# Performance work log

Hardware: AMD Instinct MI355X
Metric: run time of the kernel (lower is better)

## Reference

```python
"""Hybrid interleaved streaming-encoder trunk (DEPTH layers).

Layer i uses token mixer (i mod 3):
  0 = differential attention (two softmax maps per head, learned lambda, chunk-causal block mask, NoPE)
  1 = forgetting attention (FoX: softmax logits + cumulative log forget gate, per-frame causal, QK-norm, output gate)
  2 = gated DeltaNet (short causal conv on q/k/v, per-head decay, chunked gated delta rule)
Every mixer is followed by a dense SwiGLU channel mixer. Pre-RMSNorm before every
sub-layer, plain residual adds, one final RMSNorm.

Input  x: (BATCH, SEQ, D_MODEL) float32.   Output: (BATCH, SEQ, D_MODEL).
"""
import math
import jax
import jax.numpy as jnp
from jax import lax

D_MODEL = 2048
BATCH = 1
SEQ = 8192
DEPTH = 4

CHUNK = 64
Q_BLOCK = 128
N_MIXERS = 3
EPS = 1e-6
D_FF = ((8 * D_MODEL) // 3 + 255) // 256 * 256

A_HEADS = D_MODEL // 256
A_HEAD_DIM = 128
A_V_DIM = 2 * A_HEAD_DIM
A_QK = 2 * A_HEADS * A_HEAD_DIM
A_OUT = A_HEADS * A_V_DIM
A_IN = 2 * A_QK + A_OUT

B_HEADS = D_MODEL // 128
B_HEAD_DIM = 128
B_W = B_HEADS * B_HEAD_DIM
B_IN = 4 * B_W + B_HEADS

C_QK_HEADS = D_MODEL // 128
C_V_HEADS = 2 * C_QK_HEADS
C_HEAD_DIM = 128
C_QK = C_QK_HEADS * C_HEAD_DIM
C_VW = C_V_HEADS * C_HEAD_DIM
C_CONV = 4
C_IN = 2 * C_QK + 2 * C_VW + 2 * C_V_HEADS

N_A = (DEPTH + 2) // 3
N_B = (DEPTH + 1) // 3
N_C = DEPTH // 3


def rms_norm(x, w):
    xf = x.astype(jnp.float32)
    y = xf * lax.rsqrt(jnp.mean(xf * xf, axis=-1, keepdims=True) + EPS)
    return (y * w.astype(jnp.float32)).astype(x.dtype)


def l2_normalize(x):
    xf = x.astype(jnp.float32)
    return xf * lax.rsqrt(jnp.sum(xf * xf, axis=-1, keepdims=True) + EPS)


def to_query_blocks(t):
    b, s = t.shape[:2]
    t = t.reshape((b, s // Q_BLOCK, Q_BLOCK) + t.shape[2:])
    return jnp.moveaxis(t, 1, 0)


def from_query_blocks(t):
    t = jnp.moveaxis(t, 0, 1)
    return t.reshape((t.shape[0], -1) + t.shape[3:])


def diff_lambda_init(layer_idx):
    return 0.8 - 0.6 * math.exp(-0.3 * layer_idx)


def differential_attention(xn, w_in, w_out, lam_q1, lam_k1, lam_q2, lam_k2, sub_norm, lambda_init):
    b, s, _ = xn.shape
    q, k, v = jnp.split(xn @ w_in, [A_QK, 2 * A_QK], axis=-1)
    q = q.reshape(b, s, 2, A_HEADS, A_HEAD_DIM)
    k = k.reshape(b, s, 2, A_HEADS, A_HEAD_DIM)
    v = v.reshape(b, s, A_HEADS, A_V_DIM)
    f32 = jnp.float32
    lam = (jnp.exp(jnp.sum((lam_q1 * lam_k1).astype(f32)))
           - jnp.exp(jnp.sum((lam_q2 * lam_k2).astype(f32))) + lambda_init)
    scale = A_HEAD_DIM ** -0.5
    k_chunk = jnp.arange(s) // CHUNK

    def block(args):
        qb, qpos = args
        sc = jnp.einsum('bqmhd,bkmhd->bmhqk', qb, k, preferred_element_type=f32) * scale
        visible = k_chunk[None, :] <= (qpos // CHUNK)[:, None]
        p = jax.nn.softmax(jnp.where(visible, sc, -jnp.inf), axis=-1)
        a = p[:, 0] - lam * p[:, 1]
        return jnp.einsum('bhqk,bkhe->bqhe', a.astype(v.dtype), v)

    qpos = jnp.arange(s).reshape(-1, Q_BLOCK)
    o = from_query_blocks(lax.map(block, (to_query_blocks(q), qpos)))
    o = rms_norm(o, sub_norm) * (1.0 - lambda_init)
    return o.reshape(b, s, A_OUT) @ w_out


def forgetting_attention(xn, w_in, w_out, forget_bias, q_norm, k_norm):
    b, s, _ = xn.shape
    f32 = jnp.float32
    q, k, v, gate, f_logit = jnp.split(xn @ w_in, [B_W, 2 * B_W, 3 * B_W, 4 * B_W], axis=-1)
    q = rms_norm(q.reshape(b, s, B_HEADS, B_HEAD_DIM), q_norm)
    k = rms_norm(k.reshape(b, s, B_HEADS, B_HEAD_DIM), k_norm)
    v = v.reshape(b, s, B_HEADS, B_HEAD_DIM)
    log_f = jax.nn.log_sigmoid((f_logit + forget_bias).astype(f32))
    cum = jnp.cumsum(log_f, axis=1)
    cum_k = jnp.transpose(cum, (0, 2, 1))
    scale = B_HEAD_DIM ** -0.5
    kpos = jnp.arange(s)

    def block(args):
        qb, cq, qpos = args
        sc = jnp.einsum('bqhd,bkhd->bhqk', qb, k, preferred_element_type=f32) * scale
        sc = sc + jnp.transpose(cq, (0, 2, 1))[..., :, None] - cum_k[..., None, :]
        visible = kpos[None, :] <= qpos[:, None]
        p = jax.nn.softmax(jnp.where(visible, sc, -jnp.inf), axis=-1)
        return jnp.einsum('bhqk,bkhd->bqhd', p.astype(v.dtype), v)

    qpos = jnp.arange(s).reshape(-1, Q_BLOCK)
    o = from_query_blocks(lax.map(block, (to_query_blocks(q), to_query_blocks(cum), qpos)))
    o = o.reshape(b, s, B_W) * jax.nn.sigmoid(gate)
    return o @ w_out


def causal_depthwise_conv(x, w):
    kw = w.shape[0]
    s = x.shape[1]
    xp = jnp.pad(x, ((0, 0), (kw - 1, 0), (0, 0)))
    return sum(xp[:, j:j + s, :] * w[j] for j in range(kw))


def chunked_gated_delta_rule(q, k, v, g, beta):
    b, s, h, dk = q.shape
    dv = v.shape[-1]
    n = s // CHUNK
    out_dtype = v.dtype
    f32 = jnp.float32

    def chunks(t):
        t = jnp.moveaxis(t.astype(f32), 2, 1)
        return t.reshape((b, h, n, CHUNK) + t.shape[3:])

    q, k, v, g, beta = chunks(q), chunks(k), chunks(v), chunks(g), chunks(beta)
    gc = jnp.cumsum(g, axis=-1)
    causal = jnp.tril(jnp.ones((CHUNK, CHUNK), dtype=bool))
    strict = jnp.tril(jnp.ones((CHUNK, CHUNK), dtype=bool), -1)
    decay = jnp.exp(jnp.where(causal, gc[..., :, None] - gc[..., None, :], -jnp.inf))
    kb = k * beta[..., None]
    lower = jnp.where(strict, jnp.einsum('bhnid,bhnjd->bhnij', kb, k) * decay, 0.0)
    tmat = lower + jnp.eye(CHUNK, dtype=f32)
    rhs = jnp.concatenate([v * beta[..., None], kb * jnp.exp(gc)[..., None]], axis=-1)
    sol = lax.linalg.triangular_solve(tmat, rhs, left_side=True, lower=True, unit_diagonal=True)
    u, w = sol[..., :dv], sol[..., dv:]
    intra = jnp.where(causal, jnp.einsum('bhnid,bhnjd->bhnij', q, k) * decay, 0.0)
    g_last = gc[..., -1]
    q_dec = q * jnp.exp(gc)[..., None]
    k_dec = k * jnp.exp(g_last[..., None] - gc)[..., None]
    xs = (jnp.moveaxis(q_dec, 2, 0), jnp.moveaxis(k_dec, 2, 0), jnp.moveaxis(u, 2, 0),
          jnp.moveaxis(w, 2, 0), jnp.moveaxis(intra, 2, 0), jnp.moveaxis(g_last, 2, 0))

    def step(state, inp):
        qd, kd, ui, wi, ai, gl = inp
        v_new = ui - jnp.einsum('bhcd,bhde->bhce', wi, state)
        o = jnp.einsum('bhcd,bhde->bhce', qd, state) + jnp.einsum('bhij,bhje->bhie', ai, v_new)
        state = state * jnp.exp(gl)[..., None, None] + jnp.einsum('bhcd,bhce->bhde', kd, v_new)
        return state, o

    state0 = jnp.zeros((b, h, dk, dv), dtype=f32)
    _, o = lax.scan(step, state0, xs)
    o = jnp.moveaxis(o, 0, 2).reshape(b, h, s, dv)
    return jnp.moveaxis(o, 1, 2).astype(out_dtype)


def gated_deltanet(xn, w_in, w_out, conv_w, a_log, dt_bias, out_norm):
    b, s, _ = xn.shape
    f32 = jnp.float32
    qkv, z, beta_logit, a = jnp.split(
        xn @ w_in, [2 * C_QK + C_VW, 2 * C_QK + 2 * C_VW, 2 * C_QK + 2 * C_VW + C_V_HEADS], axis=-1)
    qkv = jax.nn.silu(causal_depthwise_conv(qkv, conv_w))
    q, k, v = jnp.split(qkv, [C_QK, 2 * C_QK], axis=-1)
    rep = C_V_HEADS // C_QK_HEADS
    q = jnp.repeat(l2_normalize(q.reshape(b, s, C_QK_HEADS, C_HEAD_DIM)), rep, axis=2) * (C_HEAD_DIM ** -0.5)
    k = jnp.repeat(l2_normalize(k.reshape(b, s, C_QK_HEADS, C_HEAD_DIM)), rep, axis=2)
    v = v.reshape(b, s, C_V_HEADS, C_HEAD_DIM)
    beta = jax.nn.sigmoid(beta_logit.astype(f32))
    g = -jnp.exp(a_log.astype(f32)) * jax.nn.softplus((a + dt_bias).astype(f32))
    o = chunked_gated_delta_rule(q, k, v, g, beta)
    o = rms_norm(o, out_norm) * jax.nn.silu(z.reshape(b, s, C_V_HEADS, C_HEAD_DIM))
    return o.reshape(b, s, C_VW) @ w_out


def swiglu(xn, w_gate, w_up, w_down):
    return (jax.nn.silu(xn @ w_gate) * (xn @ w_up)) @ w_down


def setup_inputs(seed: int = 0) -> dict:
    key = jax.random.key(seed)
    ks = jax.random.split(key, 32)
    f32 = jnp.float32

    def nrm(i, shape, scale):
        return jax.random.normal(ks[i], shape, f32) * scale

    def gain(i, shape):
        return 1.0 + 0.05 * jax.random.normal(ks[i], shape, f32)

    dt = jnp.exp(jax.random.uniform(ks[25], (N_C, C_V_HEADS), f32, math.log(1e-3), math.log(1e-1)))
    dt_bias = dt + jnp.log(-jnp.expm1(-dt))
    a_log = jnp.log(jax.random.uniform(ks[26], (N_C, C_V_HEADS), f32, 1.0, 16.0))
    forget_bias = jax.random.uniform(ks[27], (N_B, B_HEADS), f32, 1.0, 4.0)
    return {
        'x': nrm(0, (BATCH, SEQ, D_MODEL), 1.0),
        'mix_norm': gain(1, (DEPTH, D_MODEL)),
        'ffn_norm': gain(2, (DEPTH, D_MODEL)),
        'final_norm': gain(3, (D_MODEL,)),
        'a_w_in': nrm(4, (N_A, D_MODEL, A_IN), D_MODEL ** -0.5),
        'a_w_out': nrm(5, (N_A, A_OUT, D_MODEL), A_OUT ** -0.5),
        'a_lam_q1': nrm(6, (N_A, A_HEAD_DIM), 0.1),
        'a_lam_k1': nrm(7, (N_A, A_HEAD_DIM), 0.1),
        'a_lam_q2': nrm(8, (N_A, A_HEAD_DIM), 0.1),
        'a_lam_k2': nrm(9, (N_A, A_HEAD_DIM), 0.1),
        'a_sub_norm': gain(10, (N_A, A_V_DIM)),
        'b_w_in': nrm(11, (N_B, D_MODEL, B_IN), D_MODEL ** -0.5),
        'b_w_out': nrm(12, (N_B, B_W, D_MODEL), B_W ** -0.5),
        'b_forget_bias': forget_bias,
        'b_q_norm': gain(13, (N_B, B_HEAD_DIM)),
        'b_k_norm': gain(14, (N_B, B_HEAD_DIM)),
        'c_w_in': nrm(15, (N_C, D_MODEL, C_IN), D_MODEL ** -0.5),
        'c_w_out': nrm(16, (N_C, C_VW, D_MODEL), C_VW ** -0.5),
        'c_conv_w': nrm(17, (N_C, C_CONV, 2 * C_QK + C_VW), C_CONV ** -0.5),
        'c_a_log': a_log,
        'c_dt_bias': dt_bias,
        'c_out_norm': gain(18, (N_C, C_HEAD_DIM)),
        'ffn_w_gate': nrm(19, (DEPTH, D_MODEL, D_FF), D_MODEL ** -0.5),
        'ffn_w_up': nrm(20, (DEPTH, D_MODEL, D_FF), D_MODEL ** -0.5),
        'ffn_w_down': nrm(21, (DEPTH, D_FF, D_MODEL), D_FF ** -0.5),
    }


def reference(x, mix_norm, ffn_norm, final_norm, a_w_in, a_w_out, a_lam_q1, a_lam_k1, a_lam_q2, a_lam_k2,
              a_sub_norm, b_w_in, b_w_out, b_forget_bias, b_q_norm, b_k_norm, c_w_in, c_w_out, c_conv_w,
              c_a_log, c_dt_bias, c_out_norm, ffn_w_gate, ffn_w_up, ffn_w_down):
    h = x
    for i in range(DEPTH):
        slot = i // N_MIXERS
        xn = rms_norm(h, mix_norm[i])
        if i % N_MIXERS == 0:
            mixed = differential_attention(xn, a_w_in[slot], a_w_out[slot], a_lam_q1[slot], a_lam_k1[slot],
                                           a_lam_q2[slot], a_lam_k2[slot], a_sub_norm[slot], diff_lambda_init(i))
        elif i % N_MIXERS == 1:
            mixed = forgetting_attention(xn, b_w_in[slot], b_w_out[slot], b_forget_bias[slot],
                                         b_q_norm[slot], b_k_norm[slot])
        else:
            mixed = gated_deltanet(xn, c_w_in[slot], c_w_out[slot], c_conv_w[slot], c_a_log[slot],
                                   c_dt_bias[slot], c_out_norm[slot])
        h = h + mixed.astype(h.dtype)
        h = h + swiglu(rms_norm(h, ffn_norm[i]), ffn_w_gate[i], ffn_w_up[i], ffn_w_down[i]).astype(h.dtype)
    return rms_norm(h, final_norm)
```

## Files before the change

kernel.hip:

```cpp
#include <hip/hip_runtime.h>
#include <hip/hip_cooperative_groups.h>
#include <cstdio>
#include <cstdint>
#include <cmath>
namespace cg = cooperative_groups;
__device__ __forceinline__ int lane_asm() { int l; asm volatile("v_mbcnt_lo_u32_b32 %0, -1, 0\n\tv_mbcnt_hi_u32_b32 %0, -1, %0" : "=v"(l)); return l; }
__device__ __forceinline__ int tidw(int wv) { return wv * 64 + lane_asm(); }
__device__ __forceinline__ size_t opq(size_t v) { asm volatile("" : "+s"(v)); return v; }
__device__ __forceinline__ float shx(float v, int o) { return __builtin_bit_cast(float, __builtin_amdgcn_ds_bpermute((lane_asm() ^ o) << 2, __builtin_bit_cast(int, v))); }
__device__ __forceinline__ float shup(float v, int o) { const int l = lane_asm(); return __builtin_bit_cast(float, __builtin_amdgcn_ds_bpermute((l >= o ? l - o : l) << 2, __builtin_bit_cast(int, v))); }
__device__ __forceinline__ int opq_i(int v) { asm volatile("" : "+s"(v)); return v; }
namespace pg8 {
#define PG8_LAS __attribute__((address_space(3)))
typedef unsigned short bf16_t;
typedef short bf16x8 __attribute__((ext_vector_type(8)));
typedef float f32x4 __attribute__((ext_vector_type(4)));
typedef unsigned u32x4 __attribute__((ext_vector_type(4)));
constexpr int BM = 256, BK = 64, HALF = 128, HTB = HALF * BK * 2  , STAGE_BYTES = 8 * HTB, NXCD = 8, WGM = 8;

__host__ __device__ __forceinline__ int lds_byte(int r, int c) { const int st = (r >> 4) * 2 + (c >> 5), rr = r & 15, cc = c & 31, ob = rr * 64 + cc * 2; return st * 1024 + (ob ^ (((ob >> 9) & 1) << 5)); }
__host__ __device__ __forceinline__ void stage_rc(int b, int& R, int& C) { const int st = b / 1024, sb = b % 1024, swz = sb ^ (((sb >> 9) & 1) << 5); R = (st >> 1) * 16 + swz / 64; C = (st & 1) * 32 + (swz % 64) / 2; }
__host__ __device__ __forceinline__ int perm32(int rho) { const int n = rho >> 4, i = rho & 15; return 8 * (i >> 2) + 4 * n + (i & 3); }

struct Unit { int pm, pn, ks; };
struct Gemm { const bf16_t* A; const bf16_t* Bt; int M, N, K; int kt; };

struct StaticOrder {
    int nM, nN, nwg, G, c;
    __host__ __device__ void init(int M, int N, int G_, int c_) { nM = M / BM; nN = N / BM; nwg = nM * nN; G = G_; c = c_; }
    __host__ __device__ bool next(int i, Unit& u) const {
        const long L = (long)i * G + c; if (L >= nwg) return false;
        int wgid = (int)L; { const int q = nwg / NXCD, r = nwg % NXCD, xcd = wgid % NXCD, off = wgid / NXCD; wgid = (xcd < r ? xcd * (q + 1) : r * (q + 1) + (xcd - r) * q) + off; }
        const int nig = WGM * nN, gid = wgid / nig, fm = gid * WGM, gsz = (nM - fm) < WGM ? (nM - fm) : WGM;
        u.pm = fm + ((wgid % nig) % gsz); u.pn = (wgid % nig) / gsz; u.ks = 0; return true;
    }
    __device__ __forceinline__ void a_ready(const Unit&) const {}
    __device__ __forceinline__ void done(const Unit&) const {}
};
struct SplitKOrder {
    int nunits, G, c, SK, pn;
    __host__ __device__ void init(int M, int SK_, int pn_, int G_, int c_) { nunits = (M / BM) * SK_; G = G_; c = c_; SK = SK_; pn = pn_; }
    __host__ __device__ bool next(int i, Unit& u) const { const int L = i * G + c; if (L >= nunits) return false; u.pm = L / SK; u.ks = L % SK; u.pn = pn; return true; }
    __device__ __forceinline__ void a_ready(const Unit&) const {}
    __device__ __forceinline__ void done(const Unit&) const {}
};


__device__ __forceinline__ unsigned cvt_pk_bf16(float lo, float hi) { unsigned r; asm volatile("v_cvt_pk_bf16_f32 %0, %1, %2" : "=v"(r) : "v"(lo), "v"(hi)); return r; }
typedef unsigned u32x2v __attribute__((ext_vector_type(2)));
typedef __bf16 bf16x2v_t __attribute__((ext_vector_type(2))); typedef float f32x2v_t __attribute__((ext_vector_type(2)));
__device__ __forceinline__ unsigned cvtpk2(float lo, float hi) { f32x2v_t v = {lo, hi}; bf16x2v_t b = __builtin_convertvector(v, bf16x2v_t); return __builtin_bit_cast(unsigned, b); }
struct EpiStore {
    static constexpr bool PERM = true, AFTER_DRAIN = false;
    bf16_t* O0; int ld0; bf16_t* O1; int ld1; int split;
    float* XF; int ldx; int xsplit;
    int qcols; float qscale;
    __device__ __forceinline__ void operator()(const f32x4 (&acc)[2][2][4][2], const Unit& u, int wr, int wc, int fr, int fq) const {
        const int row0 = u.pm * BM + wr * 64 + fr; int colt = u.pn * BM;
        if (colt >= xsplit) {
#pragma unroll
            for (int ai = 0; ai < 2; ++ai)
#pragma unroll
                for (int m = 0; m < 4; ++m) { const size_t row = (size_t)(row0 + ai * HALF + m * 16);
#pragma unroll
                    for (int n = 0; n < 2; ++n) { const int c = wc * 32 + 8 * fq + 4 * n; if (c < ldx) *(f32x4*)(XF + row * ldx + c) = acc[ai][0][m][n]; } }
            return;
        }
        const float sc = (colt < qcols) ? qscale : 1.f;
        bf16_t* base = O0; int ld = ld0; if (colt >= split) { base = O1; ld = ld1; colt -= split; }
        const int col0 = colt + wc * 32 + 8 * fq;
#pragma unroll
        for (int ai = 0; ai < 2; ++ai)
#pragma unroll
            for (int m = 0; m < 4; ++m) { bf16_t* rowp = base + (size_t)(row0 + ai * HALF + m * 16) * ld + col0;
#pragma unroll
                for (int bj = 0; bj < 2; ++bj) { const f32x4 v0 = acc[ai][bj][m][0] * sc, v1 = acc[ai][bj][m][1] * sc;
                    u32x4 w; w.x = cvt_pk_bf16(v0[0], v0[1]); w.y = cvt_pk_bf16(v0[2], v0[3]); w.z = cvt_pk_bf16(v1[0], v1[1]); w.w = cvt_pk_bf16(v1[2], v1[3]);
                    *(u32x4*)(rowp + bj * HALF) = w; } }
    }
};
__device__ __forceinline__ float silu_f(float x) { return x * __builtin_amdgcn_rcpf(1.f + __expf(-x)); }
struct EpiSwiglu {
    static constexpr bool PERM = true, AFTER_DRAIN = false;
    bf16_t* O; int ld;
    __device__ __forceinline__ void operator()(const f32x4 (&acc)[2][2][4][2], const Unit& u, int wr, int wc, int fr, int fq) const {
        const int row0 = u.pm * BM + wr * 64 + fr; const int col0 = u.pn * HALF + wc * 32 + 8 * fq;
#pragma unroll
        for (int ai = 0; ai < 2; ++ai)
#pragma unroll
            for (int m = 0; m < 4; ++m) { bf16_t* rowp = O + (size_t)(row0 + ai * HALF + m * 16) * ld + col0;
                const f32x4 g0 = acc[ai][0][m][0], g1 = acc[ai][0][m][1], u0 = acc[ai][1][m][0], u1 = acc[ai][1][m][1];
                u32x4 w; w.x = cvt_pk_bf16(silu_f(g0[0]) * u0[0], silu_f(g0[1]) * u0[1]); w.y = cvt_pk_bf16(silu_f(g0[2]) * u0[2], silu_f(g0[3]) * u0[3]);
                w.z = cvt_pk_bf16(silu_f(g1[0]) * u1[0], silu_f(g1[1]) * u1[1]); w.w = cvt_pk_bf16(silu_f(g1[2]) * u1[2], silu_f(g1[3]) * u1[3]);
                *(u32x4*)rowp = w; }
    }
};
struct EpiRes {
    static constexpr bool PERM = true, AFTER_DRAIN = false;
    const float* basef; const bf16_t* baseb; bf16_t* out; int ld;
    __device__ __forceinline__ void operator()(const f32x4 (&acc)[2][2][4][2], const Unit& u, int wr, int wc, int fr, int fq) const {
        const int row0 = u.pm * BM + wr * 64 + fr; const int col0 = u.pn * BM + wc * 32 + 8 * fq;
#pragma unroll
        for (int ai = 0; ai < 2; ++ai)
#pragma unroll
            for (int m = 0; m < 4; ++m) { const size_t off = (size_t)(row0 + ai * HALF + m * 16) * ld + col0;
#pragma unroll
                for (int bj = 0; bj < 2; ++bj) { f32x4 b0, b1;
                    if (basef) { b0 = *(const f32x4*)(basef + off + bj * HALF); b1 = *(const f32x4*)(basef + off + bj * HALF + 4); }
                    else { const u32x4 w = *(const u32x4*)(baseb + off + bj * HALF);
                        b0 = (f32x4){__uint_as_float(w.x << 16), __uint_as_float(w.x & 0xffff0000u), __uint_as_float(w.y << 16), __uint_as_float(w.y & 0xffff0000u)};
                        b1 = (f32x4){__uint_as_float(w.z << 16), __uint_as_float(w.z & 0xffff0000u), __uint_as_float(w.w << 16), __uint_as_float(w.w & 0xffff0000u)}; }
                    const f32x4 o0 = b0 + acc[ai][bj][m][0], o1 = b1 + acc[ai][bj][m][1];
                    u32x4 p; p.x = cvtpk2(o0[0], o0[1]); p.y = cvtpk2(o0[2], o0[3]); p.z = cvtpk2(o1[0], o1[1]); p.w = cvtpk2(o1[2], o1[3]);
                    *(u32x4*)(out + off + bj * HALF) = p; }
                if (m & 1) asm volatile("" ::: "memory"); }
    }
};

struct EpiXF {
    static constexpr bool PERM = true, AFTER_DRAIN = false;
    float* XF; int ldx; size_t slab; int tr;
    __device__ __forceinline__ void operator()(const f32x4 (&acc)[2][2][4][2], const Unit& u, int wr, int wc, int fr, int fq) const {
        const int row0 = u.pm * BM + wr * 64 + fr; float* base = XF + (size_t)u.ks * slab;
#pragma unroll
        for (int ai = 0; ai < 2; ++ai)
#pragma unroll
            for (int m = 0; m < 4; ++m) { const size_t row = (size_t)(row0 + ai * HALF + m * 16);
#pragma unroll
                for (int n = 0; n < 2; ++n) { const int c = wc * 32 + 8 * fq + 4 * n;
                    if (c < ldx) { if (tr) {
#pragma unroll
                            for (int q = 0; q < 4; ++q) base[(size_t)(c + q) * 8192 + row] = acc[ai][0][m][n][q]; }
                        else *(f32x4*)(base + row * ldx + c) = acc[ai][0][m][n]; } } }
    }
};
template <class Epi, class Sched, bool ALIGN_EPI = false, bool SP2 = false>
__device__ __forceinline__ void gemm_phase(PG8_LAS unsigned char* lds, const Gemm g, const Sched& S, const Epi& E, int wv) {
    const int tid = tidw(wv), wid = wv, lane = tid & 63, wr = wid >> 2, wc = wid & 3, fr = lane & 15, fq = lane >> 4;
    const int K = g.K, nt = g.kt; const size_t ksl = (size_t)g.kt * BK * 2;
    unsigned voffA[2], voffB[2];
#pragma unroll
    for (int i = 0; i < 2; ++i) { int R, C; stage_rc(tid * 16 + i * 8192, R, C); const int Rb = Epi::PERM ? ((R & ~31) + perm32(R & 31)) : R;
        voffA[i] = (unsigned)(R * K + C) * 2u; voffB[i] = (unsigned)(Rb * K + C) * 2u; }
    const size_t kstep = (size_t)(BK * 2);
    const size_t hstep = (size_t)HALF * K * 2;
    const size_t tstep = 2 * hstep;
    const unsigned ldsw = (unsigned)wid * 1024u;
    const int aoff = lds_byte(wr * 64 + fr, fq * 8), boff = lds_byte(wc * 32 + fr, fq * 8);
// ... 124 lines not shown
__device__ __forceinline__ unsigned cvtpk(float lo, float hi) { f32x2 v = {lo, hi}; bf16x2_t b = __builtin_convertvector(v, bf16x2_t); return __builtin_bit_cast(unsigned, b); }
__device__ __forceinline__ float bf2f(unsigned short v) { return __uint_as_float((unsigned)v << 16); }
__device__ __forceinline__ float bflo(unsigned w) { return __uint_as_float(w << 16); }
__device__ __forceinline__ float bfhi(unsigned w) { return __uint_as_float(w & 0xffff0000u); }
__device__ __forceinline__ unsigned short f2bf(float f) { return (unsigned short)(cvtpk(f, 0.f) & 0xffffu); }
__device__ __forceinline__ float wave_sum(float v) {
#pragma unroll
    for (int o = 1; o < 64; o <<= 1) v += shx(v, o);
    return v;
}
__device__ __forceinline__ float sigmoid_f(float x) { return __builtin_amdgcn_rcpf(1.f + __expf(-x)); }
__device__ __forceinline__ float silu_m(float x) { return x * __builtin_amdgcn_rcpf(1.f + __expf(-x)); }
__device__ __forceinline__ float softplus_f(float x) { return fmaxf(x, 0.f) + log1pf(__expf(-fabsf(x))); }
__device__ __forceinline__ float logsigmoid_f(float x) { return fminf(x, 0.f) - log1pf(__expf(-fabsf(x))); }

struct CvtItem { f32x4 v[16]; };
__device__ __forceinline__ void cvt_load(CvtItem& it, const float* __restrict__ W, int ldw, int c0, int nvalid, int k0, int lane) {
    const int cc = 4 * (lane & 15); const float* wp = W + (size_t)(k0 + (lane >> 4)) * ldw + c0 + cc;
#pragma unroll
    for (int i = 0; i < 16; ++i) { it.v[i] = (f32x4){0.f, 0.f, 0.f, 0.f}; if (cc < nvalid) it.v[i] = *(const f32x4*)(wp + (size_t)(4 * i) * ldw); }
}
__device__ __forceinline__ void cvt_finish(const CvtItem& it, int nvalid, int k0, bf16_t* __restrict__ WT, int K, int drow0, LAS float* scr, int lane) {
    const int cc = 4 * (lane & 15);
#pragma unroll
    for (int i = 0; i < 16; ++i) { const int kk = 4 * i + (lane >> 4);
        LAS float* s = scr + kk * 65 + cc; s[0] = it.v[i][0]; s[1] = it.v[i][1]; s[2] = it.v[i][2]; s[3] = it.v[i][3]; }
    asm volatile("s_waitcnt lgkmcnt(0)" ::: "memory");
    const int c = lane & 7;
#pragma unroll
    for (int j = 0; j < 8; ++j) { const int n = 8 * j + (lane >> 3); const LAS float* s = scr + (8 * c) * 65 + n;
        u32x4 o; o.x = cvtpk(s[0], s[65]); o.y = cvtpk(s[2 * 65], s[3 * 65]); o.z = cvtpk(s[4 * 65], s[5 * 65]); o.w = cvtpk(s[6 * 65], s[7 * 65]);
        if (n < nvalid) *(u32x4*)(WT + (size_t)(drow0 + n) * K + k0 + 8 * c) = o; }
    asm volatile("s_waitcnt lgkmcnt(0)" ::: "memory");
}
__device__ __forceinline__ void cvt_matrix(const float* W, int ldw, int col0, int ncols, int K, bf16_t* WT, int dmode, int drow_off, LAS float* scr, int gw, int ngw, int lane) {
    const int nb = (ncols + 63) >> 6, items = (K >> 6) * nb;
#define CVT_DECODE(it_) const int kb = (it_) / nb, nbk = (it_) - kb * nb, n0 = nbk << 6; const int nvalid = (ncols - n0) < 64 ? (ncols - n0) : 64; \
        const int drow0 = dmode == 0 ? drow_off + n0 : ((n0 >> 7) << 8) + (n0 & 127) + (dmode == 2 ? 128 : 0);
    CvtItem A, B;
    int it = gw;
    if (it < items) { CVT_DECODE(it) (void)drow0; cvt_load(A, W, ldw, col0 + n0, nvalid, kb << 6, lane); }
    for (; it < items; it += 2 * ngw) {
        if (it + ngw < items) { CVT_DECODE(it + ngw) (void)drow0; cvt_load(B, W, ldw, col0 + n0, nvalid, kb << 6, lane); }
        { CVT_DECODE(it) cvt_finish(A, nvalid, kb << 6, WT, K, drow0, scr, lane); }
        if (it + 2 * ngw < items) { CVT_DECODE(it + 2 * ngw) (void)drow0; cvt_load(A, W, ldw, col0 + n0, nvalid, kb << 6, lane); }
        if (it + ngw < items) { CVT_DECODE(it + ngw) cvt_finish(B, nvalid, kb << 6, WT, K, drow0, scr, lane); }
    }
#undef CVT_DECODE
}

template <bool OUTF, bool COPY = false> __device__ __forceinline__ void norm_rows(const float* __restrict__ X, const float* __restrict__ w, bf16_t* __restrict__ Ob, float* __restrict__ Of, int gw, int ngw, int lane, float* __restrict__ Cp = nullptr) {
    for (int m0 = gw * 4; m0 < M; m0 += ngw * 4) {
        f32x4 v[4][8]; float s[4] = {0.f, 0.f, 0.f, 0.f};
#pragma unroll
        for (int q = 0; q < 4; ++q) { const f32x4* xr = (const f32x4*)(X + (size_t)(m0 + q) * DM) + lane;
#pragma unroll
            for (int j = 0; j < 8; ++j) v[q][j] = xr[64 * j]; }
#pragma unroll
        for (int q = 0; q < 4; ++q) { const int m = m0 + q;
#pragma unroll
// ... 17 lines not shown
#pragma unroll
        for (int q = 0; q < R; ++q) { const int m = m0 + q; float f[4][8]; float s = 0.f;
#pragma unroll
            for (int j = 0; j < 4; ++j) { const u32x4 x = v[q][j]; f[j][0] = bflo(x.x); f[j][1] = bfhi(x.x); f[j][2] = bflo(x.y); f[j][3] = bfhi(x.y); f[j][4] = bflo(x.z); f[j][5] = bfhi(x.z); f[j][6] = bflo(x.w); f[j][7] = bfhi(x.w);
#pragma unroll
                for (int i = 0; i < 8; ++i) s += f[j][i] * f[j][i]; }
            const float r = rsqrtf(wave_sum(s) * (1.f / DM) + EPS);
#pragma unroll
            for (int j = 0; j < 4; ++j) { const f32x4 w0 = *(const f32x4*)(w + j * 512 + lane * 8), w1 = *(const f32x4*)(w + j * 512 + lane * 8 + 4);
                const f32x4 o0 = (f32x4){f[j][0], f[j][1], f[j][2], f[j][3]} * r * w0, o1 = (f32x4){f[j][4], f[j][5], f[j][6], f[j][7]} * r * w1;
                if (OUTF) { *(f32x4*)(Of + (size_t)m * DM + j * 512 + lane * 8) = o0; *(f32x4*)(Of + (size_t)m * DM + j * 512 + lane * 8 + 4) = o1; }
                else { u32x4 p; p.x = cvtpk(o0[0], o0[1]); p.y = cvtpk(o0[2], o0[3]); p.z = cvtpk(o1[0], o1[1]); p.w = cvtpk(o1[2], o1[3]); *(u32x4*)(Ob + (size_t)m * DM + j * 512 + lane * 8) = p; } } }
    }
}

namespace att {
constexpr int NW = 8, QBLK = 32, KVBLK = 64;
constexpr int SHM_V = 16384, SHM_K = 16384;
constexpr int OFF_K = 2 * SHM_V, OFF_WS = OFF_K + 2 * SHM_K, OFF_CK = OFF_WS + NW * 64 * 4, LDS_ATT = OFF_CK + 2 * 256;
constexpr float THR = 8.f;
#define KSWZ(row, colB) ((row) * 256 + ((colB) ^ (((row) & 7) << 4)))
#define SBAR() __builtin_amdgcn_sched_barrier(0)
__device__ __forceinline__ int crow(int r, int hi) { return (r & 3) + 8 * (r >> 2) + 4 * hi; }
template <int MODE> __device__ __forceinline__ void maskp(f32x16& p0, f32x16& p1, int t, int NT, int qb, int wid, int qrel, int hi) {
    const float NEG = -INFINITY;
    if (MODE == 0) { if (t > 4 * qb + (wid >> 1)) {
#pragma unroll
            for (int r = 0; r < 16; ++r) { p0[r] = NEG; p1[r] = NEG; } } }
    else { if (t >= NT - 4) { const int d = qrel - (64 * (t - (NT - 4)) + 4 * hi);
#pragma unroll
// ... 532 lines not shown
#define Wgu ((bf16_t*)WSP(WS_WGU))
#define Wd ((bf16_t*)WSP(WS_WD))
#define H ((bf16_t*)WSP(WS_H))
#define XN ((bf16_t*)WSP(WS_XN))
#define PROJ ((bf16_t*)WSP(WS_PROJ))
#define ZB ((bf16_t*)WSP(WS_Z))
#define MIX ((bf16_t*)WSP(WS_MIX))
#define OM0 ((float*)WSP(WS_G1))
#define OM1 ((float*)WSP(WS_G2))
#define UT ((bf16_t*)WSP(WS_G1))
#define NWB ((bf16_t*)WSP(WS_G2))
#define QN ((bf16_t*)WSP(WS_G3))
#define KT ((bf16_t*)WSP(WS_G4))
#define INTRA ((bf16_t*)WSP(WS_G5))
#define XF ((float*)WSP(WS_XF))
#define NCK ((float*)WSP(WS_SM + 2 * MiB))
#define GCG ((float*)WSP(WS_SM + 3 * MiB))

    if (args.out == nullptr) grid.sync();
#pragma unroll 1
    for (int layer = 0; layer < 4; ++layer) {
        const int kind = layer % 3, slot = layer / 3;
        { PV
            if (kind == 0) { cvt_matrix(kin(4) + (size_t)slot * 2048 * 6144, 6144, 0, 6144, 2048, Win, 0, 0, scr, gw, ngw, lane);
                             cvt_matrix(kin(5) + (size_t)slot * 2048 * 2048, 2048, 0, 2048, 2048, Wout, 0, 0, scr, gw, ngw, lane); }
            else if (kind == 1) { cvt_matrix(kin(11), 8208, 0, 8208, 2048, Win, 0, 0, scr, gw, ngw, lane);
                                  cvt_matrix(kin(12), 2048, 0, 2048, 2048, Wout, 0, 0, scr, gw, ngw, lane); }
            else { cvt_matrix(kin(16), 12352, 0, 12352, 2048, Win, 0, 0, scr, gw, ngw, lane);
                   cvt_matrix(kin(17), 2048, 0, 2048, 4096, Wout, 0, 0, scr, gw, ngw, lane); }
            cvt_matrix(kin(22) + (size_t)layer * 2048 * FF, FF, 0, FF, 2048, Wgu, 1, 0, scr, gw, ngw, lane);
            cvt_matrix(kin(23) + (size_t)layer * 2048 * FF, FF, 0, FF, 2048, Wgu, 2, 0, scr, gw, ngw, lane);
            cvt_matrix(kin(24) + (size_t)layer * FF * 2048, 2048, 0, 2048, FF, Wd, 0, 0, scr, gw, ngw, lane);
            if (layer == 0) norm_rows<false>(kin(0), kin(1), XN, nullptr, gw, ngw, lane);
            else norm_rows_b<false>(H, kin(1) + layer * DM, XN, nullptr, gw, ngw, lane);
        }
        GSYNC();
        if ((EN_MIX >> kind) & 1) {
        {
            const int N = kind == 0 ? 6144 : kind == 1 ? 8192 : 12288;
            pg8::Gemm g{XN, Win, M, N, DM, DM / 64}; pg8::StaticOrder S; S.init(M, N, G, bid);
            pg8::EpiStore E;
            if (kind == 0) E = pg8::EpiStore{PROJ, 6144, PROJ, 6144, 1 << 30, XF, 16, 1 << 30, 2048, QSCALE};
            else if (kind == 1) E = pg8::EpiStore{PROJ, 8192, PROJ, 8192, 1 << 30, XF, 16, 8192, 0, 1.f};
            else E = pg8::EpiStore{PROJ, 8192, ZB, 4096, 8192, XF, 64, 12288, 0, 1.f};
            pg8::gemm_phase<pg8::EpiStore, pg8::StaticOrder, true, true>(L, g, S, E, WV);
            if (kind != 0) {
                pg8::Gemm g2{XN, Win, M, N + 256, DM, 4}; pg8::SplitKOrder S2; S2.init(M, 8, N / 256, G, bid);
                pg8::EpiXF E2{XF, kind == 1 ? 16 : 64, XSLAB, kind == 1 ? 1 : 0};
                pg8::gemm_phase<pg8::EpiXF, pg8::SplitKOrder, true, true>(L, g2, S2, E2, WV);
            }
        }
        GSYNC();
        if (kind == 0) { {
            for (int idx = VCU; idx < 1024; idx += G) { const int v = idx & 255, i = idx >> 8, vh = v >> 3, s = v & 7; const int qb = i == 0 ? s : i == 1 ? 15 - s : i == 2 ? 16 + s : 31 - s;
                const int mp = vh >> 4, hd = (vh >> 1) & 7, vhalf = vh & 1;
                const bf16_t* Qb = PROJ + (size_t)(256 * qb) * 6144 + mp * 1024 + hd * 128; const bf16_t* Kh = PROJ + 2048 + mp * 1024 + hd * 128; const bf16_t* Vh = PROJ + 4096 + hd * 256 + vhalf * 128;
                float* Of = (mp ? OM1 : OM0) + (size_t)(256 * qb) * 2048 + hd * 256 + vhalf * 128;
                att::attn_unit<0, 6144, 2>(Qb, Kh, Vh, qb, nullptr, Of, nullptr, nullptr, (char*)lds, WV); } }
            GSYNC();
            PV
            diff_combine(OM0, OM1, kin(6) + slot * 128, kin(7) + slot * 128, kin(8) + slot * 128, kin(9) + slot * 128, kin(10) + slot * 256,
                         0.8f - 0.6f * expf(-0.3f * (float)layer), MIX, gw, ngw, lane);
        } else if (kind == 1) { { PV
// ... 3 lines not shown
            for (int idx = VCU; idx < 512; idx += G) { const int v = idx & 255, i = idx >> 8, hd = v >> 4, s = v & 15; const int qb = i == 0 ? s : 31 - s;
                const bf16_t* Qb = PROJ + (size_t)(256 * qb) * 8192 + hd * 128; const bf16_t* Kh = PROJ + 2048 + hd * 128; const bf16_t* Vh = PROJ + 4096 + hd * 128;
                att::attn_unit<1, 8192, 1>(Qb, Kh, Vh, qb, NCK + (size_t)hd * M, nullptr, MIX + (size_t)(256 * qb) * 2048 + hd * 128, PROJ + (size_t)(256 * qb) * 8192 + 6144 + hd * 128, (char*)lds, WV); }
        } else {
            for (int u = bid; u < 2048; u += G) gdn::prep_unit(u & 15, u >> 4, PROJ, XF, kin(18), kin(19), kin(20), QN, KT, UT, NWB, INTRA, GCG, L, WV);
            GSYNC();
            for (int wi = bid; wi < 256; wi += G) gdn::scan_item(wi & 31, wi >> 5, QN, KT, UT, NWB, INTRA, GCG, PROJ  , L, WV);
            GSYNC();
            PV
            gdn_post(PROJ, ZB, kin(21), MIX, gw, ngw, lane);
        }
        GSYNC();
        {
            const int K = kind == 2 ? 4096 : 2048;
            pg8::Gemm g{MIX, Wout, M, DM, K, K / 64}; pg8::StaticOrder S; S.init(M, DM, G, bid);
            pg8::EpiRes E{layer == 0 ? kin(0) : (const float*)nullptr, H, H, DM};
            pg8::gemm_phase<pg8::EpiRes, pg8::StaticOrder, true, true>(L, g, S, E, WV);
        }
        GSYNC();
        }
        if (EN_FFN) {
        { PV norm_rows_b<false>(H, kin(2) + layer * DM, XN, nullptr, gw, ngw, lane); }
        GSYNC();
        {
            pg8::Gemm g{XN, Wgu, M, 2 * FF, DM, DM / 64}; pg8::StaticOrder S; S.init(M, 2 * FF, G, bid);
            pg8::EpiSwiglu E{PROJ, FF};
            pg8::gemm_phase<pg8::EpiSwiglu, pg8::StaticOrder, true, true>(L, g, S, E, WV);
        }
        GSYNC();
        {
            pg8::Gemm g{PROJ, Wd, M, DM, FF, FF / 64}; pg8::StaticOrder S; S.init(M, DM, G, bid);
            pg8::EpiRes E{nullptr, H, H, DM};
            pg8::gemm_phase<pg8::EpiRes, pg8::StaticOrder, true, true>(L, g, S, E, WV);
        }
        GSYNC();
        }
    }
    { PV norm_rows_b<true, 2>(H, kin(3), nullptr, args.out, gw, ngw, lane); }
}

extern "C" void kernel_launch(void* const* d_in, const int* in_sizes, int n_in, void* d_out, int out_size, void* d_ws, size_t ws_size, hipStream_t stream) {
    static int grid_blocks = 0;
    if (grid_blocks == 0) {
        if (n_in != 25 || out_size != M * DM || ws_size < WS_END) { fprintf(stderr, "kernel_launch: unexpected shapes (n_in %d, out %d, ws %zu)\n", n_in, out_size, ws_size); grid_blocks = -1; return; }
        int dev = 0, cus = 0, per_cu = 0;
        hipGetDevice(&dev); hipDeviceGetAttribute(&cus, hipDeviceAttributeMultiprocessorCount, dev);
        hipFuncSetAttribute((const void*)mega_fwd, hipFuncAttributeMaxDynamicSharedMemorySize, LDS_BYTES);
// ... 15 lines not shown
```

Before: 5.913 ms.

## Fold RMSNorm into GEMM weights and epilogues, drop separate norm passes

Folds the pre-RMSNorm gain vectors into the bf16 weight conversion and applies the per-row inverse RMS in the GEMM epilogues. The residual-add epilogue now emits per-row partial sums of squares, which later GEMMs turn into an LDS table of reciprocal norms. This removes the standalone norm_rows passes and one grid-wide sync per FFN sublayer, and the GEMMs read the residual stream H directly. In exchange every epilogue does extra LDS lookups and multiplies, and rounding changes because normalization is now applied after the bf16 matmul.

```diff
diff --git a/kernel.hip b/kernel.hip
--- a/kernel.hip
+++ b/kernel.hip
@@ -22,7 +22,7 @@
 __host__ __device__ __forceinline__ void stage_rc(int b, int& R, int& C) { const int st = b / 1024, sb = b % 1024, swz = sb ^ (((sb >> 9) & 1) << 5); R = (st >> 1) * 16 + swz / 64; C = (st & 1) * 32 + (swz % 64) / 2; }
 __host__ __device__ __forceinline__ int perm32(int rho) { const int n = rho >> 4, i = rho & 15; return 8 * (i >> 2) + 4 * n + (i & 3); }
 
-struct Unit { int pm, pn, ks; };
+struct Unit { int pm, pn, ks, ui; };
 struct Gemm { const bf16_t* A; const bf16_t* Bt; int M, N, K; int kt; };
 
 struct StaticOrder {
@@ -32,7 +32,7 @@
         const long L = (long)i * G + c; if (L >= nwg) return false;
         int wgid = (int)L; { const int q = nwg / NXCD, r = nwg % NXCD, xcd = wgid % NXCD, off = wgid / NXCD; wgid = (xcd < r ? xcd * (q + 1) : r * (q + 1) + (xcd - r) * q) + off; }
         const int nig = WGM * nN, gid = wgid / nig, fm = gid * WGM, gsz = (nM - fm) < WGM ? (nM - fm) : WGM;
-        u.pm = fm + ((wgid % nig) % gsz); u.pn = (wgid % nig) / gsz; u.ks = 0; return true;
+        u.pm = fm + ((wgid % nig) % gsz); u.pn = (wgid % nig) / gsz; u.ks = 0; u.ui = i; return true;
     }
     __device__ __forceinline__ void a_ready(const Unit&) const {}
     __device__ __forceinline__ void done(const Unit&) const {}
@@ -40,7 +40,7 @@
 struct SplitKOrder {
     int nunits, G, c, SK, pn;
     __host__ __device__ void init(int M, int SK_, int pn_, int G_, int c_) { nunits = (M / BM) * SK_; G = G_; c = c_; SK = SK_; pn = pn_; }
-    __host__ __device__ bool next(int i, Unit& u) const { const int L = i * G + c; if (L >= nunits) return false; u.pm = L / SK; u.ks = L % SK; u.pn = pn; return true; }
+    __host__ __device__ bool next(int i, Unit& u) const { const int L = i * G + c; if (L >= nunits) return false; u.pm = L / SK; u.ks = L % SK; u.pn = pn; u.ui = i; return true; }
     __device__ __forceinline__ void a_ready(const Unit&) const {}
     __device__ __forceinline__ void done(const Unit&) const {}
 };
@@ -50,11 +50,22 @@
 typedef unsigned u32x2v __attribute__((ext_vector_type(2)));
 typedef __bf16 bf16x2v_t __attribute__((ext_vector_type(2))); typedef float f32x2v_t __attribute__((ext_vector_type(2)));
 __device__ __forceinline__ unsigned cvtpk2(float lo, float hi) { f32x2v_t v = {lo, hi}; bf16x2v_t b = __builtin_convertvector(v, bf16x2v_t); return __builtin_bit_cast(unsigned, b); }
+constexpr int RT_OFF = 131072;
+template <class Sched> __device__ __forceinline__ void build_rinv_table(PG8_LAS unsigned char* lds, const Sched& S, const float* RSS, int tid) {
+    PG8_LAS float* RT = (PG8_LAS float*)(lds + RT_OFF); Unit u;
+    for (int i = 0; i < 12 && S.next(i, u); ++i) { if (tid < 256) { const float* p = RSS + ((size_t)u.pm * BM + tid) * 32; float s = 0.f;
+#pragma unroll
+            for (int j = 0; j < 8; ++j) { const f32x4 a = *(const f32x4*)(p + 4 * j); s += (a[0] + a[1]) + (a[2] + a[3]); }
+            RT[i * 256 + tid] = rsqrtf(s * (1.f / 2048.f) + 1e-6f); } }
+    __syncthreads();
+}
+__device__ __forceinline__ float row_rinv(const PG8_LAS float* RT, const Unit& u, int rl) { return RT[u.ui * 256 + rl]; }
 struct EpiStore {
     static constexpr bool PERM = true, AFTER_DRAIN = false;
     bf16_t* O0; int ld0; bf16_t* O1; int ld1; int split;
     float* XF; int ldx; int xsplit;
     int qcols; float qscale;
+    const PG8_LAS float* RT;
     __device__ __forceinline__ void operator()(const f32x4 (&acc)[2][2][4][2], const Unit& u, int wr, int wc, int fr, int fq) const {
         const int row0 = u.pm * BM + wr * 64 + fr; int colt = u.pn * BM;
         if (colt >= xsplit) {
@@ -73,8 +84,9 @@
         for (int ai = 0; ai < 2; ++ai)
 #pragma unroll
             for (int m = 0; m < 4; ++m) { bf16_t* rowp = base + (size_t)(row0 + ai * HALF + m * 16) * ld + col0;
-#pragma unroll
-                for (int bj = 0; bj < 2; ++bj) { const f32x4 v0 = acc[ai][bj][m][0] * sc, v1 = acc[ai][bj][m][1] * sc;
+                const float rs = sc * row_rinv(RT, u, wr * 64 + fr + ai * HALF + m * 16);
+#pragma unroll
+                for (int bj = 0; bj < 2; ++bj) { const f32x4 v0 = acc[ai][bj][m][0] * rs, v1 = acc[ai][bj][m][1] * rs;
                     u32x4 w; w.x = cvt_pk_bf16(v0[0], v0[1]); w.y = cvt_pk_bf16(v0[2], v0[3]); w.z = cvt_pk_bf16(v1[0], v1[1]); w.w = cvt_pk_bf16(v1[2], v1[3]);
                     *(u32x4*)(rowp + bj * HALF) = w; } }
     }
@@ -82,14 +94,15 @@
 __device__ __forceinline__ float silu_f(float x) { return x * __builtin_amdgcn_rcpf(1.f + __expf(-x)); }
 struct EpiSwiglu {
     static constexpr bool PERM = true, AFTER_DRAIN = false;
-    bf16_t* O; int ld;
+    bf16_t* O; int ld; const PG8_LAS float* RT;
     __device__ __forceinline__ void operator()(const f32x4 (&acc)[2][2][4][2], const Unit& u, int wr, int wc, int fr, int fq) const {
         const int row0 = u.pm * BM + wr * 64 + fr; const int col0 = u.pn * HALF + wc * 32 + 8 * fq;
 #pragma unroll
         for (int ai = 0; ai < 2; ++ai)
 #pragma unroll
             for (int m = 0; m < 4; ++m) { bf16_t* rowp = O + (size_t)(row0 + ai * HALF + m * 16) * ld + col0;
-                const f32x4 g0 = acc[ai][0][m][0], g1 = acc[ai][0][m][1], u0 = acc[ai][1][m][0], u1 = acc[ai][1][m][1];
+                const float rs = row_rinv(RT, u, wr * 64 + fr + ai * HALF + m * 16);
+                const f32x4 g0 = acc[ai][0][m][0] * rs, g1 = acc[ai][0][m][1] * rs, u0 = acc[ai][1][m][0] * rs, u1 = acc[ai][1][m][1] * rs;
                 u32x4 w; w.x = cvt_pk_bf16(silu_f(g0[0]) * u0[0], silu_f(g0[1]) * u0[1]); w.y = cvt_pk_bf16(silu_f(g0[2]) * u0[2], silu_f(g0[3]) * u0[3]);
                 w.z = cvt_pk_bf16(silu_f(g1[0]) * u1[0], silu_f(g1[1]) * u1[1]); w.w = cvt_pk_bf16(silu_f(g1[2]) * u1[2], silu_f(g1[3]) * u1[3]);
                 *(u32x4*)rowp = w; }
@@ -97,13 +110,13 @@
 };
 struct EpiRes {
     static constexpr bool PERM = true, AFTER_DRAIN = false;
-    const float* basef; const bf16_t* baseb; bf16_t* out; int ld;
+    const float* basef; const bf16_t* baseb; bf16_t* out; int ld; float* RSSo;
     __device__ __forceinline__ void operator()(const f32x4 (&acc)[2][2][4][2], const Unit& u, int wr, int wc, int fr, int fq) const {
         const int row0 = u.pm * BM + wr * 64 + fr; const int col0 = u.pn * BM + wc * 32 + 8 * fq;
 #pragma unroll
         for (int ai = 0; ai < 2; ++ai)
 #pragma unroll
-            for (int m = 0; m < 4; ++m) { const size_t off = (size_t)(row0 + ai * HALF + m * 16) * ld + col0;
+            for (int m = 0; m < 4; ++m) { const size_t off = (size_t)(row0 + ai * HALF + m * 16) * ld + col0; float ss = 0.f;
 #pragma unroll
                 for (int bj = 0; bj < 2; ++bj) { f32x4 b0, b1;
                     if (basef) { b0 = *(const f32x4*)(basef + off + bj * HALF); b1 = *(const f32x4*)(basef + off + bj * HALF + 4); }
@@ -112,26 +125,29 @@
                         b1 = (f32x4){__uint_as_float(w.z << 16), __uint_as_float(w.z & 0xffff0000u), __uint_as_float(w.w << 16), __uint_as_float(w.w & 0xffff0000u)}; }
                     const f32x4 o0 = b0 + acc[ai][bj][m][0], o1 = b1 + acc[ai][bj][m][1];
                     u32x4 p; p.x = cvtpk2(o0[0], o0[1]); p.y = cvtpk2(o0[2], o0[3]); p.z = cvtpk2(o1[0], o1[1]); p.w = cvtpk2(o1[2], o1[3]);
-                    *(u32x4*)(out + off + bj * HALF) = p; }
+                    *(u32x4*)(out + off + bj * HALF) = p;
+                    ss += ((o0[0] * o0[0] + o0[1] * o0[1]) + (o0[2] * o0[2] + o0[3] * o0[3])) + ((o1[0] * o1[0] + o1[1] * o1[1]) + (o1[2] * o1[2] + o1[3] * o1[3])); }
+                ss += shx(ss, 16); ss += shx(ss, 32);
+                if (fq == 0) RSSo[(size_t)(row0 + ai * HALF + m * 16) * 32 + 4 * u.pn + wc] = ss;
                 if (m & 1) asm volatile("" ::: "memory"); }
     }
 };
 
 struct EpiXF {
     static constexpr bool PERM = true, AFTER_DRAIN = false;
-    float* XF; int ldx; size_t slab; int tr;
+    float* XF; int ldx; size_t slab; int tr; const PG8_LAS float* RT;
     __device__ __forceinline__ void operator()(const f32x4 (&acc)[2][2][4][2], const Unit& u, int wr, int wc, int fr, int fq) const {
         const int row0 = u.pm * BM + wr * 64 + fr; float* base = XF + (size_t)u.ks * slab;
 #pragma unroll
         for (int ai = 0; ai < 2; ++ai)
 #pragma unroll
-            for (int m = 0; m < 4; ++m) { const size_t row = (size_t)(row0 + ai * HALF + m * 16);
+            for (int m = 0; m < 4; ++m) { const size_t row = (size_t)(row0 + ai * HALF + m * 16); const float rs = row_rinv(RT, u, wr * 64 + fr + ai * HALF + m * 16);
 #pragma unroll
                 for (int n = 0; n < 2; ++n) { const int c = wc * 32 + 8 * fq + 4 * n;
                     if (c < ldx) { if (tr) {
 #pragma unroll
-                            for (int q = 0; q < 4; ++q) base[(size_t)(c + q) * 8192 + row] = acc[ai][0][m][n][q]; }
-                        else *(f32x4*)(base + row * ldx + c) = acc[ai][0][m][n]; } } }
+                            for (int q = 0; q < 4; ++q) base[(size_t)(c + q) * 8192 + row] = acc[ai][0][m][n][q] * rs; }
+                        else *(f32x4*)(base + row * ldx + c) = acc[ai][0][m][n] * rs; } } }
     }
 };
 template <class Epi, class Sched, bool ALIGN_EPI = false, bool SP2 = false>
@@ -286,17 +302,17 @@
 __device__ __forceinline__ float softplus_f(float x) { return fmaxf(x, 0.f) + log1pf(__expf(-fabsf(x))); }
 __device__ __forceinline__ float logsigmoid_f(float x) { return fminf(x, 0.f) - log1pf(__expf(-fabsf(x))); }
 
-struct CvtItem { f32x4 v[16]; };
-__device__ __forceinline__ void cvt_load(CvtItem& it, const float* __restrict__ W, int ldw, int c0, int nvalid, int k0, int lane) {
+struct CvtItem { f32x4 v[16]; float g[16]; };
+__device__ __forceinline__ void cvt_load(CvtItem& it, const float* __restrict__ W, int ldw, int c0, int nvalid, int k0, int lane, const float* __restrict__ wn) {
     const int cc = 4 * (lane & 15); const float* wp = W + (size_t)(k0 + (lane >> 4)) * ldw + c0 + cc;
 #pragma unroll
-    for (int i = 0; i < 16; ++i) { it.v[i] = (f32x4){0.f, 0.f, 0.f, 0.f}; if (cc < nvalid) it.v[i] = *(const f32x4*)(wp + (size_t)(4 * i) * ldw); }
+    for (int i = 0; i < 16; ++i) { it.v[i] = (f32x4){0.f, 0.f, 0.f, 0.f}; if (cc < nvalid) it.v[i] = *(const f32x4*)(wp + (size_t)(4 * i) * ldw); it.g[i] = wn ? wn[k0 + 4 * i + (lane >> 4)] : 1.f; }
 }
 __device__ __forceinline__ void cvt_finish(const CvtItem& it, int nvalid, int k0, bf16_t* __restrict__ WT, int K, int drow0, LAS float* scr, int lane) {
     const int cc = 4 * (lane & 15);
 #pragma unroll
     for (int i = 0; i < 16; ++i) { const int kk = 4 * i + (lane >> 4);
-        LAS float* s = scr + kk * 65 + cc; s[0] = it.v[i][0]; s[1] = it.v[i][1]; s[2] = it.v[i][2]; s[3] = it.v[i][3]; }
+        LAS float* s = scr + kk * 65 + cc; const float g = it.g[i]; s[0] = it.v[i][0] * g; s[1] = it.v[i][1] * g; s[2] = it.v[i][2] * g; s[3] = it.v[i][3] * g; }
     asm volatile("s_waitcnt lgkmcnt(0)" ::: "memory");
     const int c = lane & 7;
 #pragma unroll
@@ -305,17 +321,17 @@
         if (n < nvalid) *(u32x4*)(WT + (size_t)(drow0 + n) * K + k0 + 8 * c) = o; }
     asm volatile("s_waitcnt lgkmcnt(0)" ::: "memory");
 }
-__device__ __forceinline__ void cvt_matrix(const float* W, int ldw, int col0, int ncols, int K, bf16_t* WT, int dmode, int drow_off, LAS float* scr, int gw, int ngw, int lane) {
+__device__ __forceinline__ void cvt_matrix(const float* W, int ldw, int col0, int ncols, int K, bf16_t* WT, int dmode, int drow_off, LAS float* scr, int gw, int ngw, int lane, const float* wn = nullptr) {
     const int nb = (ncols + 63) >> 6, items = (K >> 6) * nb;
 #define CVT_DECODE(it_) const int kb = (it_) / nb, nbk = (it_) - kb * nb, n0 = nbk << 6; const int nvalid = (ncols - n0) < 64 ? (ncols - n0) : 64; \
         const int drow0 = dmode == 0 ? drow_off + n0 : ((n0 >> 7) << 8) + (n0 & 127) + (dmode == 2 ? 128 : 0);
     CvtItem A, B;
     int it = gw;
-    if (it < items) { CVT_DECODE(it) (void)drow0; cvt_load(A, W, ldw, col0 + n0, nvalid, kb << 6, lane); }
+    if (it < items) { CVT_DECODE(it) (void)drow0; cvt_load(A, W, ldw, col0 + n0, nvalid, kb << 6, lane, wn); }
     for (; it < items; it += 2 * ngw) {
-        if (it + ngw < items) { CVT_DECODE(it + ngw) (void)drow0; cvt_load(B, W, ldw, col0 + n0, nvalid, kb << 6, lane); }
+        if (it + ngw < items) { CVT_DECODE(it + ngw) (void)drow0; cvt_load(B, W, ldw, col0 + n0, nvalid, kb << 6, lane, wn); }
         { CVT_DECODE(it) cvt_finish(A, nvalid, kb << 6, WT, K, drow0, scr, lane); }
-        if (it + 2 * ngw < items) { CVT_DECODE(it + 2 * ngw) (void)drow0; cvt_load(A, W, ldw, col0 + n0, nvalid, kb << 6, lane); }
+        if (it + 2 * ngw < items) { CVT_DECODE(it + 2 * ngw) (void)drow0; cvt_load(A, W, ldw, col0 + n0, nvalid, kb << 6, lane, wn); }
         if (it + ngw < items) { CVT_DECODE(it + ngw) cvt_finish(B, nvalid, kb << 6, WT, K, drow0, scr, lane); }
     }
 #undef CVT_DECODE
@@ -363,6 +379,20 @@
     }
 }
 
+__device__ __forceinline__ void prologue_rows(const float* __restrict__ X, bf16_t* __restrict__ XB, float* __restrict__ RSSc, int gw, int ngw, int lane) {
+    for (int m0 = gw * 2; m0 < M; m0 += ngw * 2) { f32x4 v[2][8];
+#pragma unroll
+        for (int q = 0; q < 2; ++q)
+#pragma unroll
+            for (int j = 0; j < 8; ++j) v[q][j] = *((const f32x4*)(X + (size_t)(m0 + q) * DM) + lane + 64 * j);
+#pragma unroll
+        for (int q = 0; q < 2; ++q) { const int m = m0 + q; float s = 0.f;
+#pragma unroll
+            for (int j = 0; j < 8; ++j) { s += (v[q][j][0] * v[q][j][0] + v[q][j][1] * v[q][j][1]) + (v[q][j][2] * v[q][j][2] + v[q][j][3] * v[q][j][3]);
+                u32x2 p; p.x = cvtpk(v[q][j][0], v[q][j][1]); p.y = cvtpk(v[q][j][2], v[q][j][3]); *((u32x2*)(XB + (size_t)m * DM) + lane + 64 * j) = p; }
+            s = wave_sum(s);
+            if (lane < 32) RSSc[(size_t)m * 32 + lane] = lane == 0 ? s : 0.f; } }
+}
 namespace att {
 constexpr int NW = 8, QBLK = 32, KVBLK = 64;
 constexpr int SHM_V = 16384, SHM_K = 16384;
@@ -925,6 +955,8 @@
 #define KT ((bf16_t*)WSP(WS_G4))
 #define INTRA ((bf16_t*)WSP(WS_G5))
 #define XF ((float*)WSP(WS_XF))
+#define RSS ((float*)WSP(WS_SM))
+#define RT_ ((const LAS float*)(L + pg8::RT_OFF))
 #define NCK ((float*)WSP(WS_SM + 2 * MiB))
 #define GCG ((float*)WSP(WS_SM + 3 * MiB))
 
@@ -933,31 +965,33 @@
     for (int layer = 0; layer < 4; ++layer) {
         const int kind = layer % 3, slot = layer / 3;
         { PV
-            if (kind == 0) { cvt_matrix(kin(4) + (size_t)slot * 2048 * 6144, 6144, 0, 6144, 2048, Win, 0, 0, scr, gw, ngw, lane);
+            if (kind == 0) { cvt_matrix(kin(4) + (size_t)slot * 2048 * 6144, 6144, 0, 6144, 2048, Win, 0, 0, scr, gw, ngw, lane, kin(1) + layer * DM);
                              cvt_matrix(kin(5) + (size_t)slot * 2048 * 2048, 2048, 0, 2048, 2048, Wout, 0, 0, scr, gw, ngw, lane); }
-            else if (kind == 1) { cvt_matrix(kin(11), 8208, 0, 8208, 2048, Win, 0, 0, scr, gw, ngw, lane);
+            else if (kind == 1) { cvt_matrix(kin(11), 8208, 0, 8208, 2048, Win, 0, 0, scr, gw, ngw, lane, kin(1) + layer * DM);
                                   cvt_matrix(kin(12), 2048, 0, 2048, 2048, Wout, 0, 0, scr, gw, ngw, lane); }
-            else { cvt_matrix(kin(16), 12352, 0, 12352, 2048, Win, 0, 0, scr, gw, ngw, lane);
+            else { cvt_matrix(kin(16), 12352, 0, 12352, 2048, Win, 0, 0, scr, gw, ngw, lane, kin(1) + layer * DM);
                    cvt_matrix(kin(17), 2048, 0, 2048, 4096, Wout, 0, 0, scr, gw, ngw, lane); }
-            cvt_matrix(kin(22) + (size_t)layer * 2048 * FF, FF, 0, FF, 2048, Wgu, 1, 0, scr, gw, ngw, lane);
-            cvt_matrix(kin(23) + (size_t)layer * 2048 * FF, FF, 0, FF, 2048, Wgu, 2, 0, scr, gw, ngw, lane);
+            cvt_matrix(kin(22) + (size_t)layer * 2048 * FF, FF, 0, FF, 2048, Wgu, 1, 0, scr, gw, ngw, lane, kin(2) + layer * DM);
+            cvt_matrix(kin(23) + (size_t)layer * 2048 * FF, FF, 0, FF, 2048, Wgu, 2, 0, scr, gw, ngw, lane, kin(2) + layer * DM);
             cvt_matrix(kin(24) + (size_t)layer * FF * 2048, 2048, 0, 2048, FF, Wd, 0, 0, scr, gw, ngw, lane);
-            if (layer == 0) norm_rows<false>(kin(0), kin(1), XN, nullptr, gw, ngw, lane);
-            else norm_rows_b<false>(H, kin(1) + layer * DM, XN, nullptr, gw, ngw, lane);
+            if (layer == 0) prologue_rows(kin(0), XN, RSS, gw, ngw, lane);
         }
         GSYNC();
         if ((EN_MIX >> kind) & 1) {
         {
             const int N = kind == 0 ? 6144 : kind == 1 ? 8192 : 12288;
-            pg8::Gemm g{XN, Win, M, N, DM, DM / 64}; pg8::StaticOrder S; S.init(M, N, G, bid);
+            const bf16_t* Ain = layer == 0 ? (const bf16_t*)XN : (const bf16_t*)H;
+            pg8::Gemm g{Ain, Win, M, N, DM, DM / 64}; pg8::StaticOrder S; S.init(M, N, G, bid);
+            pg8::build_rinv_table(L, S, RSS, tidw(WV));
             pg8::EpiStore E;
-            if (kind == 0) E = pg8::EpiStore{PROJ, 6144, PROJ, 6144, 1 << 30, XF, 16, 1 << 30, 2048, QSCALE};
-            else if (kind == 1) E = pg8::EpiStore{PROJ, 8192, PROJ, 8192, 1 << 30, XF, 16, 8192, 0, 1.f};
-            else E = pg8::EpiStore{PROJ, 8192, ZB, 4096, 8192, XF, 64, 12288, 0, 1.f};
+            if (kind == 0) E = pg8::EpiStore{PROJ, 6144, PROJ, 6144, 1 << 30, XF, 16, 1 << 30, 2048, QSCALE, RT_};
+            else if (kind == 1) E = pg8::EpiStore{PROJ, 8192, PROJ, 8192, 1 << 30, XF, 16, 1 << 30, 0, 1.f, RT_};
+            else E = pg8::EpiStore{PROJ, 8192, ZB, 4096, 8192, XF, 64, 1 << 30, 0, 1.f, RT_};
             pg8::gemm_phase<pg8::EpiStore, pg8::StaticOrder, true, true>(L, g, S, E, WV);
             if (kind != 0) {
-                pg8::Gemm g2{XN, Win, M, N + 256, DM, 4}; pg8::SplitKOrder S2; S2.init(M, 8, N / 256, G, bid);
-                pg8::EpiXF E2{XF, kind == 1 ? 16 : 64, XSLAB, kind == 1 ? 1 : 0};
+                pg8::Gemm g2{Ain, Win, M, N + 256, DM, 4}; pg8::SplitKOrder S2; S2.init(M, 8, N / 256, G, bid);
+                pg8::build_rinv_table(L, S2, RSS, tidw(WV));
+                pg8::EpiXF E2{XF, kind == 1 ? 16 : 64, XSLAB, kind == 1 ? 1 : 0, RT_};
                 pg8::gemm_phase<pg8::EpiXF, pg8::SplitKOrder, true, true>(L, g2, S2, E2, WV);
             }
         }
@@ -991,23 +1025,22 @@
         {
             const int K = kind == 2 ? 4096 : 2048;
             pg8::Gemm g{MIX, Wout, M, DM, K, K / 64}; pg8::StaticOrder S; S.init(M, DM, G, bid);
-            pg8::EpiRes E{layer == 0 ? kin(0) : (const float*)nullptr, H, H, DM};
+            pg8::EpiRes E{layer == 0 ? kin(0) : (const float*)nullptr, H, H, DM, RSS};
             pg8::gemm_phase<pg8::EpiRes, pg8::StaticOrder, true, true>(L, g, S, E, WV);
         }
         GSYNC();
         }
         if (EN_FFN) {
-        { PV norm_rows_b<false>(H, kin(2) + layer * DM, XN, nullptr, gw, ngw, lane); }
-        GSYNC();
         {
-            pg8::Gemm g{XN, Wgu, M, 2 * FF, DM, DM / 64}; pg8::StaticOrder S; S.init(M, 2 * FF, G, bid);
-            pg8::EpiSwiglu E{PROJ, FF};
+            pg8::Gemm g{H, Wgu, M, 2 * FF, DM, DM / 64}; pg8::StaticOrder S; S.init(M, 2 * FF, G, bid);
+            pg8::build_rinv_table(L, S, RSS, tidw(WV));
+            pg8::EpiSwiglu E{PROJ, FF, RT_};
             pg8::gemm_phase<pg8::EpiSwiglu, pg8::StaticOrder, true, true>(L, g, S, E, WV);
         }
         GSYNC();
         {
             pg8::Gemm g{PROJ, Wd, M, DM, FF, FF / 64}; pg8::StaticOrder S; S.init(M, DM, G, bid);
-            pg8::EpiRes E{nullptr, H, H, DM};
+            pg8::EpiRes E{nullptr, H, H, DM, RSS};
             pg8::gemm_phase<pg8::EpiRes, pg8::StaticOrder, true, true>(L, g, S, E, WV);
         }
         GSYNC();
```

Result: no change. 5.855 ms (-1.0%).
